# Optimization experiments

Measured on AMD Instinct MI355X. Metric: run time of the kernel, lower is better.

Reference implementation:

```python
import jax, jax.numpy as jnp
from jax import lax

D_MODEL = 2048
BATCH = 2
SEQ = 4096
DEPTH = 1
DEC_BATCH = 8
DEC_SEQ = 4
PAST_LEN = 16384

HEAD_DIM = 128
MIX_WIDTH = D_MODEL
CONV_CH = D_MODEL // 4
ATTN_WIDTH = MIX_WIDTH - CONV_CH
N_ATTN_HEADS = ATTN_WIDTH // HEAD_DIM
DILATION_GROUPS = ((128, 1), (512, 4), (2048, 16))
HEADS_PER_GROUP = N_ATTN_HEADS // len(DILATION_GROUPS)
CONV_K = 31
FFN_HIDDEN = ((8 * D_MODEL + 2) // 3 + 255) // 256 * 256
ROPE_THETA = 10000.0
DEEPNORM_ALPHA = (2.0 * DEPTH) ** 0.25
DEEPNORM_BETA = (8.0 * DEPTH) ** -0.25
LN_EPS = 1e-5
Q_BLOCK = 128
ATTN_SCALE = HEAD_DIM ** -0.5
W_IN_COLS = 3 * ATTN_WIDTH + 2 * CONV_CH
SPLITS = (ATTN_WIDTH, 2 * ATTN_WIDTH, 3 * ATTN_WIDTH, 3 * ATTN_WIDTH + CONV_CH)


def _layer_norm(x, g, b):
    xf = x.astype(jnp.float32)
    mu = jnp.mean(xf, axis=-1, keepdims=True)
    var = jnp.mean(jnp.square(xf - mu), axis=-1, keepdims=True)
    return ((xf - mu) * lax.rsqrt(var + LN_EPS) * g.astype(jnp.float32) + b.astype(jnp.float32)).astype(x.dtype)


def _rope(x, pos):
    half = HEAD_DIM // 2
    inv = ROPE_THETA ** (-jnp.arange(half, dtype=jnp.float32) / half)
    ang = pos.astype(jnp.float32)[:, None] * inv[None, :]
    cos = jnp.cos(ang)[:, None, :]
    sin = jnp.sin(ang)[:, None, :]
    x1 = x[..., :half].astype(jnp.float32)
    x2 = x[..., half:].astype(jnp.float32)
    return jnp.concatenate([x1 * cos - x2 * sin, x2 * cos + x1 * sin], axis=-1).astype(x.dtype)


def _attend(s, v, spec):
    m = jnp.max(s, axis=-1, keepdims=True)
    e = jnp.exp(s - m)
    den = jnp.sum(e, axis=-1, keepdims=True)
    out = jnp.einsum(spec, (e / den).astype(v.dtype), v)
    lse = (m + jnp.log(den))[..., 0]
    return out, lse


def _dilated_prompt(q, k, v, window, dilation):
    B, S, H, Dh = q.shape
    L = S // dilation
    nk = window // dilation
    n_blk = -(-L // Q_BLOCK)
    Lp = n_blk * Q_BLOCK

    def to_classes(t):
        return t.reshape(B, L, dilation, H, Dh).transpose(0, 2, 1, 3, 4)

    qb = jnp.pad(to_classes(q), ((0, 0), (0, 0), (0, Lp - L), (0, 0), (0, 0)))
    qb = qb.reshape(B, dilation, n_blk, Q_BLOCK, H, Dh)
    kpad = ((0, 0), (0, 0), (nk, Lp - L), (0, 0), (0, 0))
    kc = jnp.pad(to_classes(k), kpad)
    vc = jnp.pad(to_classes(v), kpad)
    blk = jnp.arange(n_blk)[:, None]
    idx = blk * Q_BLOCK + jnp.arange(Q_BLOCK + nk)[None, :]
    kb = kc[:, :, idx]
    vb = vc[:, :, idx]
    s = jnp.einsum('brnqhe,brnkhe->brnhqk', qb, kb).astype(jnp.float32) * ATTN_SCALE
    qq = jnp.arange(Q_BLOCK)[:, None]
    kk = jnp.arange(Q_BLOCK + nk)[None, :]
    dist = qq - kk + nk
    kidx = blk[:, :, None] * Q_BLOCK + kk[None] - nk
    valid = (dist >= 0)[None] & (dist <= nk)[None] & (kidx >= 0)
    s = jnp.where(valid[None, None, :, None], s, -jnp.inf)
    out, lse = _attend(s, vb, 'brnhqk,brnkhe->brnqhe')
    out = out.reshape(B, dilation, Lp, H, Dh)[:, :, :L].transpose(0, 2, 1, 3, 4).reshape(B, S, H, Dh)
    lse = lse.transpose(0, 1, 2, 4, 3).reshape(B, dilation, Lp, H)[:, :, :L]
    lse = lse.transpose(0, 2, 1, 3).reshape(B, S, H)
    return out, lse


def _dilated_sample(q, k_hist, v_hist, window, dilation):
    B, T, H, Dh = q.shape
    buf = k_hist.shape[1] - T
    nk = window // dilation
    idx = buf + jnp.arange(T)[:, None] - dilation * jnp.arange(nk + 1)[None, :]
    valid = idx >= 0
    idx = jnp.maximum(idx, 0)
    kg = k_hist[:, idx]
    vg = v_hist[:, idx]
    s = jnp.einsum('bthe,btjhe->bhtj', q, kg).astype(jnp.float32) * ATTN_SCALE
    s = jnp.where(valid[None, None], s, -jnp.inf)
    out, lse = _attend(s, vg, 'bhtj,btjhe->bthe')
    return out, lse.transpose(0, 2, 1)


def _layer(x, pos, kv_bufs, conv_buf, w_in, w_out, conv_w, conv_b, conv_ln_g, conv_ln_b,
           ln1_g, ln1_b, w_gate, w_up, w_down, ln2_g, ln2_b):
    B, T, _ = x.shape
    h = jnp.einsum('btd,de->bte', x, w_in)
    q, k, v, a, g = jnp.split(h, SPLITS, axis=-1)
    q = _rope(q.reshape(B, T, N_ATTN_HEADS, HEAD_DIM), pos)
    k = _rope(k.reshape(B, T, N_ATTN_HEADS, HEAD_DIM), pos)
    v = v.reshape(B, T, N_ATTN_HEADS, HEAD_DIM)

    outs, lses, new_kv = [], [], []
    for gi, (window, dilation) in enumerate(DILATION_GROUPS):
        hs = slice(gi * HEADS_PER_GROUP, (gi + 1) * HEADS_PER_GROUP)
        qg, kg, vg = q[:, :, hs], k[:, :, hs], v[:, :, hs]
        kv_new = jnp.stack([kg, vg], axis=2)
        if kv_bufs is None:
            o, l = _dilated_prompt(qg, kg, vg, window, dilation)
            keep = min(window, T)
            new_kv.append(kv_new[:, T - keep:])
        else:
            kv_hist = jnp.concatenate([kv_bufs[gi], kv_new], axis=1)
            o, l = _dilated_sample(qg, kv_hist[:, :, 0], kv_hist[:, :, 1], window, dilation)
            new_kv.append(kv_hist[:, T:])
        outs.append(o)
        lses.append(l)
    alpha = jax.nn.softmax(jnp.stack(lses, axis=0), axis=0)
    attn = jnp.concatenate([o * alpha[i][..., None].astype(o.dtype) for i, o in enumerate(outs)], axis=2)
    attn = attn.reshape(B, T, ATTN_WIDTH)

    u = a * jax.nn.sigmoid(g)
    if conv_buf is None:
        conv_buf = jnp.zeros((B, CONV_K - 1, CONV_CH), u.dtype)
    u_hist = jnp.concatenate([conv_buf, u], axis=1)
    c = lax.conv_general_dilated(u_hist, conv_w[:, None, :].astype(u.dtype), (1,), 'VALID',
                                 dimension_numbers=('NWC', 'WIO', 'NWC'),
                                 feature_group_count=CONV_CH) + conv_b
    c = jax.nn.silu(_layer_norm(c, conv_ln_g, conv_ln_b))
    new_conv = u_hist[:, -(CONV_K - 1):]

    mix = jnp.einsum('bte,ed->btd', jnp.concatenate([attn, c], axis=-1), w_out)
    x1 = _layer_norm(DEEPNORM_ALPHA * x + mix, ln1_g, ln1_b)
    f = jax.nn.silu(jnp.einsum('btd,df->btf', x1, w_gate)) * jnp.einsum('btd,df->btf', x1, w_up)
    f = jnp.einsum('btf,fd->btd', f, w_down)
    x2 = _layer_norm(DEEPNORM_ALPHA * x1 + f, ln2_g, ln2_b)
    return x2, new_kv, new_conv


def setup_inputs(seed: int = 0) -> dict:
    key = jax.random.key(seed)
    ks = jax.random.split(key, 20)
    f32 = jnp.float32
    nrm = lambda k, shape: jax.random.normal(k, shape, f32)
    bufs = [min(w, PAST_LEN) for (w, _) in DILATION_GROUPS]
    kv_shape = lambda n: (DEPTH, DEC_BATCH, n, 2, HEADS_PER_GROUP, HEAD_DIM)
    col_scale = jnp.concatenate([jnp.ones((2 * ATTN_WIDTH,), f32),
                                 jnp.full((ATTN_WIDTH + CONV_CH,), DEEPNORM_BETA, f32),
                                 jnp.ones((CONV_CH,), f32)])
    return {
        'x_prompt': nrm(ks[0], (BATCH, SEQ, D_MODEL)),
        'x_sample': nrm(ks[1], (DEC_BATCH, DEC_SEQ, D_MODEL)),
        'cache_kv_w128': nrm(ks[2], kv_shape(bufs[0])),
        'cache_kv_w512': nrm(ks[3], kv_shape(bufs[1])),
        'cache_kv_w2048': nrm(ks[4], kv_shape(bufs[2])),
        'state_conv': 0.5 * nrm(ks[5], (DEPTH, DEC_BATCH, CONV_K - 1, CONV_CH)),
        'w_in': nrm(ks[6], (DEPTH, D_MODEL, W_IN_COLS)) * D_MODEL ** -0.5 * col_scale,
        'w_out': nrm(ks[7], (DEPTH, MIX_WIDTH, D_MODEL)) * MIX_WIDTH ** -0.5 * DEEPNORM_BETA,
        'conv_w': nrm(ks[8], (DEPTH, CONV_K, CONV_CH)) * CONV_K ** -0.5,
        'conv_b': 0.01 * nrm(ks[9], (DEPTH, CONV_CH)),
        'conv_ln_g': 1.0 + 0.01 * nrm(ks[10], (DEPTH, CONV_CH)),
        'conv_ln_b': 0.01 * nrm(ks[11], (DEPTH, CONV_CH)),
        'ln1_g': 1.0 + 0.01 * nrm(ks[12], (DEPTH, D_MODEL)),
        'ln1_b': 0.01 * nrm(ks[13], (DEPTH, D_MODEL)),
        'w_gate': nrm(ks[14], (DEPTH, D_MODEL, FFN_HIDDEN)) * D_MODEL ** -0.5 * DEEPNORM_BETA,
        'w_up': nrm(ks[15], (DEPTH, D_MODEL, FFN_HIDDEN)) * D_MODEL ** -0.5 * DEEPNORM_BETA,
        'w_down': nrm(ks[16], (DEPTH, FFN_HIDDEN, D_MODEL)) * FFN_HIDDEN ** -0.5 * DEEPNORM_BETA,
        'ln2_g': 1.0 + 0.01 * nrm(ks[17], (DEPTH, D_MODEL)),
        'ln2_b': 0.01 * nrm(ks[18], (DEPTH, D_MODEL)),
    }


def reference(x_prompt, x_sample, cache_kv_w128, cache_kv_w512, cache_kv_w2048, state_conv,
              w_in, w_out, conv_w, conv_b, conv_ln_g, conv_ln_b, ln1_g, ln1_b,
              w_gate, w_up, w_down, ln2_g, ln2_b):
    pos_p = jnp.arange(x_prompt.shape[1], dtype=jnp.int32)
    pos_s = PAST_LEN + jnp.arange(x_sample.shape[1], dtype=jnp.int32)
    xp, xs = x_prompt, x_sample
    kvp = [[], [], []]
    kvs = [[], [], []]
    convp, convs = [], []
    for l in range(DEPTH):
        params = (w_in[l], w_out[l], conv_w[l], conv_b[l], conv_ln_g[l], conv_ln_b[l],
                  ln1_g[l], ln1_b[l], w_gate[l], w_up[l], w_down[l], ln2_g[l], ln2_b[l])
        xp, nkv_p, nconv_p = _layer(xp, pos_p, None, None, *params)
        bufs = (cache_kv_w128[l], cache_kv_w512[l], cache_kv_w2048[l])
        xs, nkv_s, nconv_s = _layer(xs, pos_s, bufs, state_conv[l], *params)
        for gi in range(len(DILATION_GROUPS)):
            kvp[gi].append(nkv_p[gi])
            kvs[gi].append(nkv_s[gi])
        convp.append(nconv_p)
        convs.append(nconv_s)
    y_prompt, y_sample = xp, xs
    new_kv_w128_prompt = jnp.stack(kvp[0], axis=0)
    new_kv_w512_prompt = jnp.stack(kvp[1], axis=0)
    new_kv_w2048_prompt = jnp.stack(kvp[2], axis=0)
    new_conv_prompt = jnp.stack(convp, axis=0)
    new_kv_w128_sample = jnp.stack(kvs[0], axis=0)
    new_kv_w512_sample = jnp.stack(kvs[1], axis=0)
    new_kv_w2048_sample = jnp.stack(kvs[2], axis=0)
    new_conv_sample = jnp.stack(convs, axis=0)
    return (y_prompt, y_sample, new_kv_w128_prompt, new_kv_w512_prompt, new_kv_w2048_prompt, new_conv_prompt,
            new_kv_w128_sample, new_kv_w512_sample, new_kv_w2048_sample, new_conv_sample)
```

## Files before the change

kernel.hip:

```cpp
#include <hip/hip_runtime.h>
#include <hip/hip_cooperative_groups.h>
#include <cstdio>
namespace cg = cooperative_groups;

#define LAS __attribute__((address_space(3)))
typedef unsigned short bf16_t;
typedef short bf16x8 __attribute__((ext_vector_type(8)));
typedef short bf16x4 __attribute__((ext_vector_type(4)));
typedef float f32x4 __attribute__((ext_vector_type(4)));
typedef unsigned u32x4 __attribute__((ext_vector_type(4)));
typedef unsigned u32x2 __attribute__((ext_vector_type(2)));

constexpr int DM = 2048, SEQ = 4096, MP = 8192, MS = 32, MT = MP + MS, MPAD = 8448;
constexpr int AW = 1536, CCH = 512, NIN = 5632, FH = 5632;
constexpr float ALPHA = 1.189207115002721f;
constexpr float LN_EPS = 1e-5f;
constexpr float QSCALE = 0.08838834764831845f * 1.4426950408889634f;

constexpr size_t O_KVP0 = (size_t)MT * DM;
constexpr size_t O_KVP1 = O_KVP0 + 2 * 128 * 1024;
constexpr size_t O_KVP2 = O_KVP1 + 2 * 512 * 1024;
constexpr size_t O_CONVP = O_KVP2 + 2 * 2048 * 1024;
constexpr size_t O_KVS0 = O_CONVP + 2 * 30 * 512;
constexpr size_t O_KVS1 = O_KVS0 + 8 * 128 * 1024;
// ... 92 lines not shown
            const unsigned tg = og / nx;
            if (og + 1u == (tg + 1u) * nx) xb_add(&bar[XB_TOPGEN], 1u);
            else XB_SPIN(xb_ld(&bar[XB_TOPGEN]) == tg, bar);
            __builtin_amdgcn_fence(__ATOMIC_ACQUIRE, "agent");
            xb_add(&bar[XB_XGEN(b.x)], 1u);
            asm volatile("s_waitcnt vmcnt(0)" ::: "memory");
        } else {
            XB_SPIN(xb_ld(&bar[XB_XGEN(b.x)]) == gen, bar);
            __builtin_amdgcn_fence(__ATOMIC_ACQUIRE, "agent");
            asm volatile("s_waitcnt vmcnt(0)" ::: "memory");
        }
    }
    __syncthreads();
}

constexpr int BM = 256, BK = 64, HALF = 128, HTB = HALF * BK * 2, STAGE_BYTES = 8 * HTB, NXCD = 8, WGM = 8;
__device__ __forceinline__ int lds_byte(int r, int c) { const int st = (r >> 4) * 2 + (c >> 5), rr = r & 15, cc = c & 31, ob = rr * 64 + cc * 2; return st * 1024 + (ob ^ (((ob >> 9) & 1) << 5)); }
__device__ __forceinline__ void stage_rc(int b, int& R, int& C) { const int st = b / 1024, sb = b % 1024, swz = sb ^ (((sb >> 9) & 1) << 5); R = (st >> 1) * 16 + swz / 64; C = (st & 1) * 32 + (swz % 64) / 2; }
struct Unit { int pm, pn; };
struct Gemm { const bf16_t* A; const bf16_t* Bt; int M, N, K; };
struct StaticOrder {
    int nM, nN, nwg, G, c;
    __device__ void init(int M, int N, int G_, int c_) { nM = M / BM; nN = N / BM; nwg = nM * nN; G = G_; c = c_; }
    __device__ bool next(int i, Unit& u) const {
        const long L = (long)i * G + c; if (L >= nwg) return false;
        int wgid = (int)L; { const int q = nwg / NXCD, r = nwg % NXCD, xcd = wgid % NXCD, off = wgid / NXCD; wgid = (xcd < r ? xcd * (q + 1) : r * (q + 1) + (xcd - r) * q) + off; }
        const int nig = WGM * nN, gid = wgid / nig, fm = gid * WGM, gsz = (nM - fm) < WGM ? (nM - fm) : WGM;
        u.pm = fm + ((wgid % nig) % gsz); u.pn = (wgid % nig) / gsz; return true;
    }
};

template <class Epi>
__device__ __forceinline__ void gemm_phase(LAS unsigned char* lds, const Gemm g, const StaticOrder& S, const Epi& E) {
    const int tid = threadIdx.x, wid = __builtin_amdgcn_readfirstlane(tid >> 6), lane = tid & 63, wr = wid >> 2, wc = wid & 3, fr = lane & 15, fq = lane >> 4;
    const int K = g.K, nt = K / BK;
    unsigned voffA[2];
#pragma unroll
    for (int i = 0; i < 2; ++i) { int R, C; stage_rc(tid * 16 + i * 8192, R, C); voffA[i] = (unsigned)(R * K + C) * 2u; }
    const size_t kstep = (size_t)(BK * 2);
    const size_t hstep = (size_t)HALF * K * 2;
    const size_t tstep = 2 * hstep;
    const unsigned ldsw = (unsigned)wid * 1024u;
    const int aoff = lds_byte(wr * 64 + fr, fq * 8), boff = lds_byte(wc * 32 + fr, fq * 8);
#define PG8_SA(b, h) (((b) * 2 + (h)) * HTB)
#define PG8_SB(b, h) ((4 + (b) * 2 + (h)) * HTB)
#define PG8_STAGE(bufoff, gbase, voff) do { _Pragma("unroll") for (int _i = 0; _i < 2; ++_i) \
        __builtin_amdgcn_global_load_lds((const unsigned*)((const char*)(gbase) + (voff)[_i]), (LAS unsigned*)(lds + (bufoff) + ldsw + _i * 8192), 16, 0, 0); } while (0)
#define PG8_LDA(dst, b, h) do { _Pragma("unroll") for (int m = 0; m < 4; ++m) _Pragma("unroll") for (int k = 0; k < 2; ++k) dst[m][k] = *(const LAS bf16x8*)(lds + PG8_SA(b, h) + aoff + m * 2048 + k * 1024); } while (0)
#define PG8_LDB(dst, b, h) do { _Pragma("unroll") for (int n = 0; n < 2; ++n) _Pragma("unroll") for (int k = 0; k < 2; ++k) dst[n][k] = *(const LAS bf16x8*)(lds + PG8_SB(b, h) + boff + n * 2048 + k * 1024); } while (0)
#define PG8_MMA(ai, bj, At, Bt) do { __builtin_amdgcn_s_setprio(1); _Pragma("unroll") for (int m = 0; m < 4; ++m) _Pragma("unroll") for (int n = 0; n < 2; ++n) _Pragma("unroll") for (int k = 0; k < 2; ++k) \
        acc[ai][bj][m][n] = __builtin_amdgcn_mfma_f32_16x16x32_bf16(Bt[n][k], At[m][k], acc[ai][bj][m][n], 0, 0, 0); __builtin_amdgcn_s_setprio(0); } while (0)
#define PG8_WAIT_V(n) asm volatile("s_waitcnt vmcnt(" #n ")" ::: "memory")
#define PG8_WAIT_L(n) asm volatile("s_waitcnt lgkmcnt(" #n ")" ::: "memory")
#define PG8_BAR __builtin_amdgcn_s_barrier()
#define PG8_SCHED __builtin_amdgcn_sched_barrier(0)
    Unit cur, nxt; int ui = 0;
    if (!S.next(0, cur)) return;
    f32x4 acc[2][2][4][2];
#pragma unroll
    for (int a = 0; a < 2; ++a)
#pragma unroll
        for (int b = 0; b < 2; ++b)
#pragma unroll
            for (int m = 0; m < 4; ++m)
#pragma unroll
                for (int n = 0; n < 2; ++n) acc[a][b][m][n] = (f32x4){0.f, 0.f, 0.f, 0.f};
    bf16x8 At[4][2], B0[2][2], B1[2][2];
// ... 48 lines not shown
#undef PG8_STAGE
#undef PG8_LDA
#undef PG8_LDB
#undef PG8_MMA
#undef PG8_WAIT_V
#undef PG8_WAIT_L
#undef PG8_BAR
#undef PG8_SCHED
}

__device__ __forceinline__ float* kv_out_ptr(float* out, int r, int gi, bool& ok) {
    const int keep = 128 << (2 * gi);
    ok = false;
    if (r < MP) {
        const int b = r >> 12, t = r & 4095;
        if (t < SEQ - keep) return out;
        ok = true;
        const size_t base = gi == 0 ? O_KVP0 : (gi == 1 ? O_KVP1 : O_KVP2);
        return out + base + ((size_t)(b * keep + t - (SEQ - keep))) * 1024;
    }
    if (r < MT) {
        const int b = (r - MP) >> 2, t = (r - MP) & 3;
        ok = true;
        const size_t base = gi == 0 ? O_KVS0 : (gi == 1 ? O_KVS1 : O_KVS2);
        return out + base + ((size_t)(b * keep + keep - 4 + t)) * 1024;
    }
    return out;
}

struct EpiIn {
    bf16_t *Qb, *Kb, *Vb; float* U; const float* rope; float* out;
    __device__ __forceinline__ void operator()(const f32x4 (&acc)[2][2][4][2], const Unit& u, int wr, int wc, int fr, int fq) const {
        const int pn = u.pn;
#pragma unroll
        for (int ai = 0; ai < 2; ++ai)
#pragma unroll
            for (int m = 0; m < 4; ++m) {
                const int r = u.pm * 256 + ai * 128 + wr * 64 + m * 16 + fr;
                if (pn < 12) {
                    const int pidx = r < MP ? (r & 4095) : (r < MT ? 4096 + ((r - MP) & 3) : 0);
                    const f32x4* rp = (const f32x4*)(rope + ((size_t)pidx * 64 + 16 * wc + 4 * fq) * 2);
                    const f32x4 cs0 = rp[0], cs1 = rp[1];
                    const f32x4 c = {cs0[0], cs0[2], cs1[0], cs1[2]}, s = {cs0[1], cs0[3], cs1[1], cs1[3]};
                    const int col = 16 * wc + 4 * fq;
#pragma unroll
                    for (int bj = 0; bj < 2; ++bj) {
                        const f32x4 x1 = acc[ai][bj][m][0], x2 = acc[ai][bj][m][1];
                        f32x4 o1 = x1 * c - x2 * s, o2 = x2 * c + x1 * s;
                        const int hq = 2 * pn + bj;
                        if (pn < 6) {
                            o1 = o1 * QSCALE; o2 = o2 * QSCALE;
                            bf16_t* dst = Qb + (size_t)r * AW + hq * 128 + col;
                            *(u32x2*)dst = pack4(o1); *(u32x2*)(dst + 64) = pack4(o2);
                        } else {
                            const int hk = hq - 12;
                            bf16_t* dst = Kb + (size_t)r * AW + hk * 128 + col;
                            *(u32x2*)dst = pack4(o1); *(u32x2*)(dst + 64) = pack4(o2);
                            bool ok; float* o = kv_out_ptr(out, r, hk >> 2, ok);
                            if (ok) { o += (hk & 3) * 128 + col; *(f32x4*)o = o1; *(f32x4*)(o + 64) = o2; }
                        }
                    }
                } else if (pn < 18) {
                    const int col = 32 * wc + 8 * fq;
#pragma unroll
                    for (int bj = 0; bj < 2; ++bj) {
                        const int hv = 2 * (pn - 12) + bj;
                        const f32x4 v0 = acc[ai][bj][m][0], v1 = acc[ai][bj][m][1];
                        *(u32x4*)(Vb + (size_t)r * AW + hv * 128 + col) = pack8(v0, v1);
                        bool ok; float* o = kv_out_ptr(out, r, hv >> 2, ok);
                        if (ok) { o += 512 + (hv & 3) * 128 + col; *(f32x4*)o = v0; *(f32x4*)(o + 4) = v1; }
                    }
                } else {
                    const int ch = 128 * (pn - 18) + 32 * wc + 8 * fq;
                    f32x4 u0, u1;
#pragma unroll
                    for (int e = 0; e < 4; ++e) { u0[e] = acc[ai][0][m][0][e] * fast_sigmoid(acc[ai][1][m][0][e]); u1[e] = acc[ai][0][m][1][e] * fast_sigmoid(acc[ai][1][m][1][e]); }
                    float* up = U + (size_t)r * CCH + ch;
                    *(f32x4*)up = u0; *(f32x4*)(up + 4) = u1;
                    float* o = nullptr;
                    if (r < MP) { const int b = r >> 12, t = r & 4095; if (t >= SEQ - 30) o = out + O_CONVP + ((size_t)(b * 30 + t - (SEQ - 30))) * CCH + ch; }
                    else if (r < MT) { const int b = (r - MP) >> 2, t = (r - MP) & 3; o = out + O_CONVS + ((size_t)(b * 30 + 26 + t)) * CCH + ch; }
                    if (o) { *(f32x4*)o = u0; *(f32x4*)(o + 4) = u1; }
                }
            }
    }
};
struct EpiOut {
    const bf16_t* Xb; bf16_t* Z;
    __device__ __forceinline__ void operator()(const f32x4 (&acc)[2][2][4][2], const Unit& u, int wr, int wc, int fr, int fq) const {
#pragma unroll
        for (int ai = 0; ai < 2; ++ai)
#pragma unroll
            for (int m = 0; m < 4; ++m) {
                const int r = u.pm * 256 + ai * 128 + wr * 64 + m * 16 + fr;
#pragma unroll
                for (int bj = 0; bj < 2; ++bj) {
                    const size_t o = (size_t)r * DM + u.pn * 256 + bj * 128 + wc * 32 + 8 * fq;
                    const u32x4 xv = *(const u32x4*)(Xb + o);
                    f32x4 z0, z1;
#pragma unroll
                    for (int k = 0; k < 2; ++k) { z0[2 * k] = __uint_as_float(xv[k] << 16); z0[2 * k + 1] = __uint_as_float(xv[k] & 0xffff0000u); z1[2 * k] = __uint_as_float(xv[2 + k] << 16); z1[2 * k + 1] = __uint_as_float(xv[2 + k] & 0xffff0000u); }
                    *(u32x4*)(Z + o) = pack8(z0 * ALPHA + acc[ai][bj][m][0], z1 * ALPHA + acc[ai][bj][m][1]);
                }
            }
    }
};
struct EpiGU {
    bf16_t* H;
    __device__ __forceinline__ void operator()(const f32x4 (&acc)[2][2][4][2], const Unit& u, int wr, int wc, int fr, int fq) const {
#pragma unroll
        for (int ai = 0; ai < 2; ++ai)
#pragma unroll
            for (int m = 0; m < 4; ++m) {
                const int r = u.pm * 256 + ai * 128 + wr * 64 + m * 16 + fr;
                const int col = 128 * u.pn + 32 * wc + 8 * fq;
                f32x4 h0, h1;
#pragma unroll
// ... 45 lines not shown
__device__ __forceinline__ void skinny_gemm(LAS unsigned char* lds, const bf16_t* A, const bf16_t* Bt, const bf16_t* resid, void* dst) {
    constexpr int K = 8 * 32 * KSTEPS;
    const int tid = threadIdx.x, w = tid >> 6, lane = tid & 63, fr = lane & 15, fq = lane >> 4;
    for (int item = blockIdx.x; item < 256; item += gridDim.x) {
        const int rh = item & 1, cb = item >> 1;
        const bf16_t* ap = A + (size_t)(rh * 16 + fr) * K + w * (32 * KSTEPS) + 8 * fq;
        const bf16_t* bp = Bt + (size_t)(cb * 16 + fr) * K + w * (32 * KSTEPS) + 8 * fq;
        f32x4 acc = {0.f, 0.f, 0.f, 0.f};
#pragma unroll (KSTEPS > 11 ? 11 : KSTEPS)
        for (int s = 0; s < KSTEPS; ++s) { const bf16x8 a = *(const bf16x8*)(ap + 32 * s), bb = *(const bf16x8*)(bp + 32 * s); acc = __builtin_amdgcn_mfma_f32_16x16x32_bf16(bb, a, acc, 0, 0, 0); }
        *(LAS f32x4*)(lds + (w * 64 + lane) * 16) = acc;
        __syncthreads();
        if (w == 0) {
            f32x4 sum = *(const LAS f32x4*)(lds + lane * 16);
#pragma unroll
            for (int ww = 1; ww < 8; ++ww) sum = sum + *(const LAS f32x4*)(lds + (ww * 64 + lane) * 16);
            const int slot = cb * 16 + 4 * fq, col = (slot & ~31) + perm8(slot & 31);
            const size_t o = (size_t)(rh * 16 + fr) * DM + col;
            const u32x2 xv = *(const u32x2*)(resid + o);
            f32x4 z; z[0] = __uint_as_float(xv[0] << 16); z[1] = __uint_as_float(xv[0] & 0xffff0000u); z[2] = __uint_as_float(xv[1] << 16); z[3] = __uint_as_float(xv[1] & 0xffff0000u);
            z = z * ALPHA + sum;
            if (DST_BF16) *(u32x2*)((bf16_t*)dst + o) = pack4(z); else *(f32x4*)((float*)dst + o) = z;
        }
        __syncthreads();
    }
}

__device__ __forceinline__ int src_col_in(int np) {
    const int pn = np >> 8, bj = (np >> 7) & 1, s = np & 127;
    if (pn < 12) { const int wc = s >> 5, n = (s >> 4) & 1, q4 = s & 15; return (2 * pn + bj) * 128 + 64 * n + 16 * wc + q4; }
    if (pn < 18) return (2 * pn + bj) * 128 + (s & ~31) + perm8(s & 31);
    return (bj ? 5120 : 4608) + 128 * (pn - 18) + (s & ~31) + perm8(s & 31);
}
__device__ __forceinline__ void cvt_unit(const float* W, int ldw, int K, int srccol, bf16_t* Bt, int nrow, int k0, int oct) {
    const float* src = W + (size_t)(k0 + 8 * oct) * ldw + srccol;
    f32x4 v[8];
#pragma unroll
    for (int j = 0; j < 8; ++j) v[j] = __builtin_nontemporal_load((const f32x4*)(src + (size_t)j * ldw));
#pragma unroll
    for (int e = 0; e < 4; ++e) {
        u32x4 o; o.x = cvt_pk_bf16(v[0][e], v[1][e]); o.y = cvt_pk_bf16(v[2][e], v[3][e]); o.z = cvt_pk_bf16(v[4][e], v[5][e]); o.w = cvt_pk_bf16(v[6][e], v[7][e]);
        *(u32x4*)(Bt + (size_t)(nrow + e) * K + k0 + 8 * oct) = o;
    }
}
constexpr int NB_IN = NIN / 32, NB_OUT = DM / 32, NB_GU = 2 * FH / 32, NB_D = DM / 32;
constexpr int U_IN = NB_IN * (DM / 64), U_OUT = NB_OUT * (DM / 64), U_GU = NB_GU * (DM / 64), U_D = NB_D * (FH / 64);
__device__ __forceinline__ void cvt_range(const Params& p, int u0, int u1, int gw, int NW) {
    unsigned char* ws = p.ws;
    const int lane = threadIdx.x & 63, grp = lane >> 3, oct = lane & 7;
    for (int it = u0 + gw; it < u1; it += NW) {
        int r = it;
        if (r < U_IN) { const int nb = r % NB_IN, kb = r / NB_IN, np = nb * 32 + 4 * grp; cvt_unit(p.w_in, NIN, DM, src_col_in(np), (bf16_t*)(ws + WS_WIN), np, kb * 64, oct); continue; }
        r -= U_IN;
        if (r < U_OUT) { const int nb = r % NB_OUT, kb = r / NB_OUT, np = nb * 32 + 4 * grp; cvt_unit(p.w_out, DM, DM, (np & ~31) + perm8(np & 31), (bf16_t*)(ws + WS_WOUT), np, kb * 64, oct); continue; }
        r -= U_OUT;
        if (r < U_GU) { const int nb = r % NB_GU, kb = r / NB_GU, np = nb * 32 + 4 * grp, pn = np >> 8, bj = (np >> 7) & 1, sl = np & 127;
            cvt_unit(bj ? p.w_up : p.w_gate, FH, DM, 128 * pn + (sl & ~31) + perm8(sl & 31), (bf16_t*)(ws + WS_WGU), np, kb * 64, oct); continue; }
        r -= U_GU;
        { const int nb = r % NB_D, kb = r / NB_D, np = nb * 32 + 4 * grp; cvt_unit(p.w_down, DM, FH, (np & ~31) + perm8(np & 31), (bf16_t*)(ws + WS_WD), np, kb * 64, oct); }
    }
}
__device__ __forceinline__ void copy_rows(const f32x4* src, f32x4* dst, size_t per_b, size_t bstride, size_t soff, size_t gt, size_t gs) {
    const size_t n = 8 * per_b;
    for (size_t i0 = gt; i0 < n; i0 += 8 * gs) {
        f32x4 v[8];
#pragma unroll
        for (int u = 0; u < 8; ++u) { const size_t i = i0 + (size_t)u * gs; if (i < n) { const size_t b = i / per_b, o = i - b * per_b; v[u] = __builtin_nontemporal_load(src + b * bstride + soff + o); } }
#pragma unroll
        for (int u = 0; u < 8; ++u) { const size_t i = i0 + (size_t)u * gs; if (i < n) { const size_t b = i / per_b, o = i - b * per_b; __builtin_nontemporal_store(v[u], dst + b * bstride + o); } }
    }
}
__device__ __forceinline__ void copy_caches(const Params& p, size_t gt, size_t gs) {
    copy_rows((const f32x4*)p.c2, (f32x4*)(p.out + O_KVS2), (size_t)(2048 - 4) * 256, (size_t)2048 * 256, 4 * 256, gt, gs);
    copy_rows((const f32x4*)p.c1, (f32x4*)(p.out + O_KVS1), (size_t)(512 - 4) * 256, (size_t)512 * 256, 4 * 256, gt, gs);
    copy_rows((const f32x4*)p.c0, (f32x4*)(p.out + O_KVS0), (size_t)(128 - 4) * 256, (size_t)128 * 256, 4 * 256, gt, gs);
    copy_rows((const f32x4*)p.sconv, (f32x4*)(p.out + O_CONVS), (size_t)26 * 128, (size_t)30 * 128, 4 * 128, gt, gs);
}
__device__ __forceinline__ void phase_convert(const Params& p, LAS unsigned char* lds) {
    const int tid = threadIdx.x, G = gridDim.x, bid = blockIdx.x;
    unsigned char* ws = p.ws;
    { bf16_t* Xb = (bf16_t*)(ws + WS_XB);
      for (size_t i = (size_t)bid * 512 + tid; i < (size_t)MT * DM / 8; i += (size_t)G * 512) {
          const size_t e = i * 8; const float* src = e < (size_t)MP * DM ? p.xp + e : p.xs + (e - (size_t)MP * DM);
          const f32x4 a = __builtin_nontemporal_load((const f32x4*)src), b = __builtin_nontemporal_load((const f32x4*)(src + 4));
          *(u32x4*)(Xb + e) = pack8(a, b); } }
    { float* rope = (float*)(ws + WS_ROPE);
      for (int i = bid * 512 + tid; i < 4100 * 64; i += G * 512) {
          const int pr = i >> 6, k = i & 63; const double pos = pr < 4096 ? (double)pr : (double)(16384 + pr - 4096);
          const double inv = exp2(-(double)k * (13.287712379549449 / 64.0));
          double sn, cs; sincos(pos * inv, &sn, &cs);
          rope[2 * i] = (float)cs; rope[2 * i + 1] = (float)sn; } }
    { const int gw = bid * 8 + (tid >> 6), NW = G * 8;
      cvt_range(p, 0, U_IN, gw, NW);
      cvt_range(p, U_IN + U_OUT, U_IN + U_OUT + U_GU, gw, NW); }
}

constexpr int MIXPROBE = 0;
__device__ __forceinline__ unsigned off_b(unsigned row, unsigned ch) { return 256u * row + 16u * (ch ^ (((row & 3) << 2) | ((row >> 2) & 3))); }

struct APItem { int b, d, rcls, n, head; };
__device__ __forceinline__ APItem ap_decode(int item) {
    APItem I; const int blk = item & 31, hs = (item >> 5) & 3, g = (item >> 7) % 3; I.b = item / 384;
    const int dsh = 2 * g; I.d = 1 << dsh; I.rcls = blk & (I.d - 1); I.n = blk >> dsh; I.head = g * 4 + hs; return I;
}
__device__ __forceinline__ void ap_load(const Params& p, const APItem& I, u32x4 (&kv)[8], u32x4 (&vv)[8]) {
    const int tid = threadIdx.x, ch = tid & 15, r0 = tid >> 4;
    const bf16_t* Kb = (const bf16_t*)(p.ws + WS_K); const bf16_t* Vb = (const bf16_t*)(p.ws + WS_V);
#pragma unroll
    for (int i = 0; i < 8; ++i) {
        const int row = r0 + 32 * i, j = 128 * (I.n - 1) + row;
        kv[i] = (u32x4){0u, 0u, 0u, 0u}; vv[i] = kv[i];
        if (j >= 0) { const size_t gi = ((size_t)(I.b * SEQ + j * I.d + I.rcls)) * AW + I.head * 128 + ch * 8; kv[i] = *(const u32x4*)(Kb + gi); vv[i] = *(const u32x4*)(Vb + gi); }
    }
}
__device__ __forceinline__ void attn_prompt_loop(const Params& p, LAS unsigned char* lds, int n_items) {
    const int tid = threadIdx.x, w = tid >> 6, lane = tid & 63, fr = lane & 15, fq = lane >> 4, G = gridDim.x;
    bf16_t* AO = (bf16_t*)(p.ws + WS_AO); float* LSE = (float*)(p.ws + WS_LSE);
    const bool xl = (G == 256);
    int rho = 0;
    int it = xl ? ((int)(blockIdx.x & 7)) * 32 + (int)(blockIdx.x >> 3) : (int)blockIdx.x;
    if (it >= n_items) return;
    u32x4 kv[8], vv[8];
    APItem I = ap_decode(it);
    ap_load(p, I, kv, vv);
    const bf16_t* Qb = (const bf16_t*)(p.ws + WS_Q);
    for (;;) {
        {
// ... 150 lines not shown
    LAS float* ct = (LAS float*)lds;
#pragma unroll
    for (int t = 0; t < 32; ++t) ct[t * CCH + ch] = acc[t];
    __syncthreads();
    {
        const int w = tid >> 6, lane = tid & 63;
        bf16_t* AO = (bf16_t*)(p.ws + WS_AO);
        const int ntok = samp ? 4 : 32;
        for (int tt = 0; tt < 4; ++tt) {
            const int t = 4 * w + tt;
            if (t < ntok) {
                float x[8]; float sm = 0.f;
#pragma unroll
                for (int i = 0; i < 8; ++i) { x[i] = ct[t * CCH + lane + 64 * i]; sm += x[i]; }
                const float mean = wave_sum(sm) * (1.0f / CCH); float s2 = 0.f;
#pragma unroll
                for (int i = 0; i < 8; ++i) { x[i] -= mean; s2 += x[i] * x[i]; }
                const float rstd = rsqrtf(wave_sum(s2) * (1.0f / CCH) + LN_EPS);
                const size_t row = samp ? (size_t)MP + b * 4 + t : (size_t)b * SEQ + t0 + t;
#pragma unroll
                for (int i = 0; i < 8; ++i) { const int c = lane + 64 * i; float y = x[i] * rstd * p.cln_g[c] + p.cln_b[c]; y = y * fast_sigmoid(y);
                    AO[row * DM + AW + c] = (bf16_t)(cvt_pk_bf16(y, 0.f) & 0xffffu); }
            }
        }
    }
    __syncthreads();
}

__device__ __forceinline__ void phase_mixers(const Params& p, LAS unsigned char* lds) {
    constexpr int N_AP = 2 * 3 * 4 * 32, N_AS = 8 * 12, N_CV = 256 + 8;
    const int G = gridDim.x;
    attn_prompt_loop(p, lds, N_AP);
    for (int it = (blockIdx.x + N_AS) % G; it < N_AS; it += G) attn_sample_item(p, lds, it);
    if constexpr (MIXPROBE == 2) { for (int it = (blockIdx.x + N_AS) % G; it < N_AS; it += G) attn_sample_item(p, lds, it); }

}

__device__ __forceinline__ void phase_alpha(const Params& p) {
    bf16_t* AO = (bf16_t*)(p.ws + WS_AO); const float* LSE = (const float*)(p.ws + WS_LSE);
    for (size_t i = (size_t)blockIdx.x * 512 + threadIdx.x; i < (size_t)MT * 12 * 16; i += (size_t)gridDim.x * 512) {
        const int c = (int)(i & 15), s = (int)((i >> 4) % 12); const size_t row = i / 192;
        const int g = s >> 2, hs = s & 3;
        const float l0 = LSE[row * 12 + hs], l1 = LSE[row * 12 + 4 + hs], l2 = LSE[row * 12 + 8 + hs];
        const float mx = fmaxf(l0, fmaxf(l1, l2));
        const float e0 = __builtin_amdgcn_exp2f(l0 - mx), e1 = __builtin_amdgcn_exp2f(l1 - mx), e2 = __builtin_amdgcn_exp2f(l2 - mx);
        const float al = (g == 0 ? e0 : (g == 1 ? e1 : e2)) / (e0 + e1 + e2);
        u32x4* ptr = (u32x4*)(AO + row * DM + s * 128 + c * 8);
        u32x4 v = *ptr;
#pragma unroll
        for (int k = 0; k < 4; ++k) { const float lo = __uint_as_float(v[k] << 16) * al, hi = __uint_as_float(v[k] & 0xffff0000u) * al; v[k] = cvt_pk_bf16(lo, hi); }
        *ptr = v;
    }
}

__device__ __forceinline__ void phase_ln(const float* src, float* dstf, bf16_t* dstb, const float* gam, const float* bet) {
    const int lane = threadIdx.x & 63, gw = blockIdx.x * 8 + (threadIdx.x >> 6), NW = gridDim.x * 8;
    f32x4 gv[8], bv[8];
#pragma unroll
    for (int j = 0; j < 8; ++j) { gv[j] = *(const f32x4*)(gam + 4 * lane + 256 * j); bv[j] = *(const f32x4*)(bet + 4 * lane + 256 * j); }
    for (int r = gw; r < MT; r += NW) {
        const float* xr = src + (size_t)r * DM + 4 * lane;
        f32x4 v[8]; float sm = 0.f;
#pragma unroll
        for (int j = 0; j < 8; ++j) { v[j] = *(const f32x4*)(xr + 256 * j); sm += (v[j][0] + v[j][1]) + (v[j][2] + v[j][3]); }
        const float mean = wave_sum(sm) * (1.0f / DM); float s2 = 0.f;
#pragma unroll
        for (int j = 0; j < 8; ++j) { v[j] = v[j] - mean; s2 += (v[j][0] * v[j][0] + v[j][1] * v[j][1]) + (v[j][2] * v[j][2] + v[j][3] * v[j][3]); }
        const float rstd = rsqrtf(wave_sum(s2) * (1.0f / DM) + LN_EPS);
#pragma unroll
        for (int j = 0; j < 8; ++j) {
            const f32x4 y = v[j] * rstd * gv[j] + bv[j];
            if (dstf) *(f32x4*)(dstf + (size_t)r * DM + 4 * lane + 256 * j) = y;
            if (dstb) *(u32x2*)(dstb + (size_t)r * DM + 4 * lane + 256 * j) = pack4(y);
        }
    }
}

__device__ __forceinline__ void phase_ln_bf16(bf16_t* X, float* yout, const float* gam, const float* bet) {
    const int lane = threadIdx.x & 63, gw = blockIdx.x * 8 + (threadIdx.x >> 6), NW = gridDim.x * 8;
    for (int r = gw; r < MT; r += NW) {
        bf16_t* xr = X + (size_t)r * DM + 8 * lane;
        float v[32]; float sm = 0.f;
#pragma unroll
        for (int j = 0; j < 4; ++j) { const u32x4 q = *(const u32x4*)(xr + 512 * j);
#pragma unroll
            for (int k = 0; k < 4; ++k) { v[8 * j + 2 * k] = __uint_as_float(q[k] << 16); v[8 * j + 2 * k + 1] = __uint_as_float(q[k] & 0xffff0000u); sm += v[8 * j + 2 * k] + v[8 * j + 2 * k + 1]; } }
        const float mean = wave_sum(sm) * (1.0f / DM); float s2 = 0.f;
#pragma unroll
        for (int i = 0; i < 32; ++i) { v[i] -= mean; s2 += v[i] * v[i]; }
        const float rstd = rsqrtf(wave_sum(s2) * (1.0f / DM) + LN_EPS);
#pragma unroll
        for (int j = 0; j < 4; ++j) {
            const f32x4 g0 = *(const f32x4*)(gam + 8 * lane + 512 * j), g1 = *(const f32x4*)(gam + 8 * lane + 512 * j + 4), b0 = *(const f32x4*)(bet + 8 * lane + 512 * j), b1 = *(const f32x4*)(bet + 8 * lane + 512 * j + 4);
            f32x4 y0, y1;
#pragma unroll
            for (int k = 0; k < 4; ++k) { y0[k] = v[8 * j + k] * rstd * g0[k] + b0[k]; y1[k] = v[8 * j + 4 + k] * rstd * g1[k] + b1[k]; }
            if (yout) { float* yr = yout + (size_t)r * DM + 8 * lane + 512 * j; __builtin_nontemporal_store(y0, (f32x4*)yr); __builtin_nontemporal_store(y1, (f32x4*)(yr + 4)); }
            else *(u32x4*)(xr + 512 * j) = pack8(y0, y1);
        }
    }
}

constexpr int REP0 = 1, REP2 = 1, REPG = 1, PROBE_NULLGU = 0, REPMASK = 0, NSYNC_PROBE = 0;
template <int MASK>
__global__ void __launch_bounds__(512, 2) fwd_kernel(Params p) {
    extern __shared__ __attribute__((aligned(16))) unsigned char shm[];
    LAS unsigned char* lds = (LAS unsigned char*)shm;
    unsigned char* ws = p.ws;
    __shared__ uint4 xb_words;
    if (threadIdx.x == 0) xb_words = make_uint4(0u, 0u, 0u, 0u);
    __syncthreads();
    const XcdBarrier xb = xcd_barrier_post((unsigned*)(ws + WS_BAR), (volatile LAS unsigned*)&xb_words);
    if (p.out == nullptr) cg::this_grid().sync();
#define GSYNC() xcd_barrier(xb)
#define PH(k) if constexpr ((MASK >> (k)) & 1)
#define SYNC(k) if constexpr (((MASK >> (k)) & 1) && (MASK & ((1 << (k)) - 1))) GSYNC();
    PH(0) for (int rep = 0; rep < REP0; ++rep) { phase_convert(p, lds); if (rep + 1 < REP0) GSYNC(); }
    SYNC(1)
    PH(1) { Gemm g{(const bf16_t*)(ws + WS_XB), (const bf16_t*)(ws + WS_WIN), MPAD, NIN, DM}; StaticOrder S; S.init(MPAD, NIN, gridDim.x, blockIdx.x);
            EpiIn E{(bf16_t*)(ws + WS_Q), (bf16_t*)(ws + WS_K), (bf16_t*)(ws + WS_V), (float*)(ws + WS_U), (const float*)(ws + WS_ROPE), p.out};
            gemm_phase(lds, g, S, E); if constexpr ((REPMASK >> 1) & 1) { GSYNC(); gemm_phase(lds, g, S, E); }
            { const int ntile = (MPAD / 256) * (NIN / 256), G = gridDim.x, full = ntile % G;
              if (full != 0 && (int)blockIdx.x >= full) { const int gw = ((int)blockIdx.x - full) * 8 + (threadIdx.x >> 6), NW = (G - full) * 8;
                  cvt_range(p, U_IN, U_IN + U_OUT, gw, NW); cvt_range(p, U_IN + U_OUT + U_GU, U_IN + U_OUT + U_GU + U_D, gw, NW); }
              else if (full == 0) { const int gw = blockIdx.x * 8 + (threadIdx.x >> 6), NW = G * 8; cvt_range(p, U_IN, U_IN + U_OUT, gw, NW); cvt_range(p, U_IN + U_OUT + U_GU, U_IN + U_OUT + U_GU + U_D, gw, NW); } } }
    SYNC(2)
    PH(2) { phase_mixers(p, lds); if constexpr (REP2 == 2) { GSYNC(); phase_mixers(p, lds); } }
    SYNC(3)
    PH(3) { for (int it = blockIdx.x; it < 256 + 8; it += gridDim.x) conv_item(p, lds, it); phase_alpha(p); }
    SYNC(4)
    PH(4) { skinny_gemm<8, true>(lds, (const bf16_t*)(ws + WS_AO) + (size_t)MP * DM, (const bf16_t*)(ws + WS_WOUT), (const bf16_t*)(ws + WS_XB) + (size_t)MP * DM, (bf16_t*)(ws + WS_Z1) + (size_t)MP * DM);
// ... 60 lines not shown
```

Measured before the change: 994.6 us.

## Batch loads across elementwise phases and move gate/up weight conversion into attention tail

Several memory-bound phases (input bf16 conversion, weight conversion, alpha rescale, bf16 LayerNorm) now issue loads for multiple independent items before doing any compute or stores. The goal is more memory-level parallelism per wave. The rope table loads in the input-projection epilogue are hoisted ahead of their use. Conversion of the gate/up weights moves out of the prologue and runs on blocks left idle after the sample-attention items, overlapping it with attention. In exchange the batched loops raise register pressure, and the relocated conversion depends on the later phase ordering and grid size.

```diff
diff --git a/kernel.hip b/kernel.hip
--- a/kernel.hip
+++ b/kernel.hip
@@ -148,7 +148,8 @@
 
 template <class Epi>
 __device__ __forceinline__ void gemm_phase(LAS unsigned char* lds, const Gemm g, const StaticOrder& S, const Epi& E) {
-    const int tid = threadIdx.x, wid = __builtin_amdgcn_readfirstlane(tid >> 6), lane = tid & 63, wr = wid >> 2, wc = wid & 3, fr = lane & 15, fq = lane >> 4;
+    int tid = threadIdx.x; asm volatile("" : "+v"(tid));
+    const int wid = __builtin_amdgcn_readfirstlane(tid >> 6), lane = tid & 63, wr = wid >> 2, wc = wid & 3, fr = lane & 15, fq = lane >> 4;
     const int K = g.K, nt = K / BK;
     unsigned voffA[2];
 #pragma unroll
@@ -263,21 +264,28 @@
     bf16_t *Qb, *Kb, *Vb; float* U; const float* rope; float* out;
     __device__ __forceinline__ void operator()(const f32x4 (&acc)[2][2][4][2], const Unit& u, int wr, int wc, int fr, int fq) const {
         const int pn = u.pn;
-#pragma unroll
-        for (int ai = 0; ai < 2; ++ai)
-#pragma unroll
-            for (int m = 0; m < 4; ++m) {
-                const int r = u.pm * 256 + ai * 128 + wr * 64 + m * 16 + fr;
-                if (pn < 12) {
+        const int rbase = u.pm * 256 + wr * 64 + fr;
+        if (pn < 12) {
+            const int col = 16 * wc + 4 * fq;
+#pragma unroll
+            for (int ai = 0; ai < 2; ++ai) {
+                f32x4 cs[4][2];
+#pragma unroll
+                for (int m = 0; m < 4; ++m) {
+                    const int r = rbase + ai * 128 + m * 16;
                     const int pidx = r < MP ? (r & 4095) : (r < MT ? 4096 + ((r - MP) & 3) : 0);
                     const f32x4* rp = (const f32x4*)(rope + ((size_t)pidx * 64 + 16 * wc + 4 * fq) * 2);
-                    const f32x4 cs0 = rp[0], cs1 = rp[1];
-                    const f32x4 c = {cs0[0], cs0[2], cs1[0], cs1[2]}, s = {cs0[1], cs0[3], cs1[1], cs1[3]};
-                    const int col = 16 * wc + 4 * fq;
+                    cs[m][0] = rp[0]; cs[m][1] = rp[1];
+                }
+#pragma unroll
+                for (int m = 0; m < 4; ++m) {
+                    const int r = rbase + ai * 128 + m * 16;
+                    const f32x4 cs0 = cs[m][0], cs1 = cs[m][1];
+                    const f32x4 c = {cs0[0], cs0[2], cs1[0], cs1[2]}, sn = {cs0[1], cs0[3], cs1[1], cs1[3]};
 #pragma unroll
                     for (int bj = 0; bj < 2; ++bj) {
                         const f32x4 x1 = acc[ai][bj][m][0], x2 = acc[ai][bj][m][1];
-                        f32x4 o1 = x1 * c - x2 * s, o2 = x2 * c + x1 * s;
+                        f32x4 o1 = x1 * c - x2 * sn, o2 = x2 * c + x1 * sn;
                         const int hq = 2 * pn + bj;
                         if (pn < 6) {
                             o1 = o1 * QSCALE; o2 = o2 * QSCALE;
@@ -291,8 +299,15 @@
                             if (ok) { o += (hk & 3) * 128 + col; *(f32x4*)o = o1; *(f32x4*)(o + 64) = o2; }
                         }
                     }
-                } else if (pn < 18) {
-                    const int col = 32 * wc + 8 * fq;
+                }
+            }
+        } else if (pn < 18) {
+            const int col = 32 * wc + 8 * fq;
+#pragma unroll
+            for (int ai = 0; ai < 2; ++ai)
+#pragma unroll
+                for (int m = 0; m < 4; ++m) {
+                    const int r = rbase + ai * 128 + m * 16;
 #pragma unroll
                     for (int bj = 0; bj < 2; ++bj) {
                         const int hv = 2 * (pn - 12) + bj;
@@ -301,8 +316,14 @@
                         bool ok; float* o = kv_out_ptr(out, r, hv >> 2, ok);
                         if (ok) { o += 512 + (hv & 3) * 128 + col; *(f32x4*)o = v0; *(f32x4*)(o + 4) = v1; }
                     }
-                } else {
-                    const int ch = 128 * (pn - 18) + 32 * wc + 8 * fq;
+                }
+        } else {
+            const int ch = 128 * (pn - 18) + 32 * wc + 8 * fq;
+#pragma unroll
+            for (int ai = 0; ai < 2; ++ai)
+#pragma unroll
+                for (int m = 0; m < 4; ++m) {
+                    const int r = rbase + ai * 128 + m * 16;
                     f32x4 u0, u1;
 #pragma unroll
                     for (int e = 0; e < 4; ++e) { u0[e] = acc[ai][0][m][0][e] * fast_sigmoid(acc[ai][1][m][0][e]); u1[e] = acc[ai][0][m][1][e] * fast_sigmoid(acc[ai][1][m][1][e]); }
@@ -313,7 +334,7 @@
                     else if (r < MT) { const int b = (r - MP) >> 2, t = (r - MP) & 3; o = out + O_CONVS + ((size_t)(b * 30 + 26 + t)) * CCH + ch; }
                     if (o) { *(f32x4*)o = u0; *(f32x4*)(o + 4) = u1; }
                 }
-            }
+        }
     }
 };
 struct EpiOut {
@@ -425,32 +446,41 @@
     if (pn < 18) return (2 * pn + bj) * 128 + (s & ~31) + perm8(s & 31);
     return (bj ? 5120 : 4608) + 128 * (pn - 18) + (s & ~31) + perm8(s & 31);
 }
-__device__ __forceinline__ void cvt_unit(const float* W, int ldw, int K, int srccol, bf16_t* Bt, int nrow, int k0, int oct) {
-    const float* src = W + (size_t)(k0 + 8 * oct) * ldw + srccol;
-    f32x4 v[8];
-#pragma unroll
-    for (int j = 0; j < 8; ++j) v[j] = __builtin_nontemporal_load((const f32x4*)(src + (size_t)j * ldw));
+struct CvtDesc { const float* src; size_t ldw; bf16_t* dst; size_t K; };
+constexpr int NB_IN = NIN / 32, NB_OUT = DM / 32, NB_GU = 2 * FH / 32, NB_D = DM / 32;
+constexpr int U_IN = NB_IN * (DM / 64), U_OUT = NB_OUT * (DM / 64), U_GU = NB_GU * (DM / 64), U_D = NB_D * (FH / 64);
+__device__ __forceinline__ CvtDesc cvt_decode(const Params& p, int it) {
+    unsigned char* ws = p.ws;
+    const int lane = threadIdx.x & 63, grp = lane >> 3, oct = lane & 7;
+    const float* W; int ldw, K, srccol, np, k0; bf16_t* Bt;
+    int r = it;
+    if (r < U_IN) { const int nb = r % NB_IN, kb = r / NB_IN; np = nb * 32 + 4 * grp; k0 = kb * 64; W = p.w_in; ldw = NIN; K = DM; srccol = src_col_in(np); Bt = (bf16_t*)(ws + WS_WIN); }
+    else if ((r -= U_IN) < U_OUT) { const int nb = r % NB_OUT, kb = r / NB_OUT; np = nb * 32 + 4 * grp; k0 = kb * 64; W = p.w_out; ldw = DM; K = DM; srccol = (np & ~31) + perm8(np & 31); Bt = (bf16_t*)(ws + WS_WOUT); }
+    else if ((r -= U_OUT) < U_GU) { const int nb = r % NB_GU, kb = r / NB_GU; np = nb * 32 + 4 * grp; k0 = kb * 64; const int pn = np >> 8, bj = (np >> 7) & 1, sl = np & 127;
+        W = bj ? p.w_up : p.w_gate; ldw = FH; K = DM; srccol = 128 * pn + (sl & ~31) + perm8(sl & 31); Bt = (bf16_t*)(ws + WS_WGU); }
+    else { r -= U_GU; const int nb = r % NB_D, kb = r / NB_D; np = nb * 32 + 4 * grp; k0 = kb * 64; W = p.w_down; ldw = DM; K = FH; srccol = (np & ~31) + perm8(np & 31); Bt = (bf16_t*)(ws + WS_WD); }
+    CvtDesc d; d.src = W + (size_t)(k0 + 8 * oct) * ldw + srccol; d.ldw = (size_t)ldw; d.dst = Bt + (size_t)np * K + k0 + 8 * oct; d.K = (size_t)K; return d;
+}
+__device__ __forceinline__ void cvt_store(const CvtDesc& d, const f32x4 (&v)[8]) {
 #pragma unroll
     for (int e = 0; e < 4; ++e) {
         u32x4 o; o.x = cvt_pk_bf16(v[0][e], v[1][e]); o.y = cvt_pk_bf16(v[2][e], v[3][e]); o.z = cvt_pk_bf16(v[4][e], v[5][e]); o.w = cvt_pk_bf16(v[6][e], v[7][e]);
-        *(u32x4*)(Bt + (size_t)(nrow + e) * K + k0 + 8 * oct) = o;
-    }
-}
-constexpr int NB_IN = NIN / 32, NB_OUT = DM / 32, NB_GU = 2 * FH / 32, NB_D = DM / 32;
-constexpr int U_IN = NB_IN * (DM / 64), U_OUT = NB_OUT * (DM / 64), U_GU = NB_GU * (DM / 64), U_D = NB_D * (FH / 64);
+        *(u32x4*)(d.dst + (size_t)e * d.K) = o;
+    }
+}
 __device__ __forceinline__ void cvt_range(const Params& p, int u0, int u1, int gw, int NW) {
-    unsigned char* ws = p.ws;
-    const int lane = threadIdx.x & 63, grp = lane >> 3, oct = lane & 7;
-    for (int it = u0 + gw; it < u1; it += NW) {
-        int r = it;
-        if (r < U_IN) { const int nb = r % NB_IN, kb = r / NB_IN, np = nb * 32 + 4 * grp; cvt_unit(p.w_in, NIN, DM, src_col_in(np), (bf16_t*)(ws + WS_WIN), np, kb * 64, oct); continue; }
-        r -= U_IN;
-        if (r < U_OUT) { const int nb = r % NB_OUT, kb = r / NB_OUT, np = nb * 32 + 4 * grp; cvt_unit(p.w_out, DM, DM, (np & ~31) + perm8(np & 31), (bf16_t*)(ws + WS_WOUT), np, kb * 64, oct); continue; }
-        r -= U_OUT;
-        if (r < U_GU) { const int nb = r % NB_GU, kb = r / NB_GU, np = nb * 32 + 4 * grp, pn = np >> 8, bj = (np >> 7) & 1, sl = np & 127;
-            cvt_unit(bj ? p.w_up : p.w_gate, FH, DM, 128 * pn + (sl & ~31) + perm8(sl & 31), (bf16_t*)(ws + WS_WGU), np, kb * 64, oct); continue; }
-        r -= U_GU;
-        { const int nb = r % NB_D, kb = r / NB_D, np = nb * 32 + 4 * grp; cvt_unit(p.w_down, DM, FH, (np & ~31) + perm8(np & 31), (bf16_t*)(ws + WS_WD), np, kb * 64, oct); }
+    for (int it = u0 + gw; it < u1; it += 2 * NW) {
+        const bool two = it + NW < u1;
+        const CvtDesc d0 = cvt_decode(p, it), d1 = cvt_decode(p, two ? it + NW : it);
+        f32x4 v0[8], v1[8];
+#pragma unroll
+        for (int j = 0; j < 8; ++j) v0[j] = __builtin_nontemporal_load((const f32x4*)(d0.src + (size_t)j * d0.ldw));
+        if (two) {
+#pragma unroll
+            for (int j = 0; j < 8; ++j) v1[j] = __builtin_nontemporal_load((const f32x4*)(d1.src + (size_t)j * d1.ldw));
+        }
+        cvt_store(d0, v0);
+        if (two) cvt_store(d1, v1);
     }
 }
 __device__ __forceinline__ void copy_rows(const f32x4* src, f32x4* dst, size_t per_b, size_t bstride, size_t soff, size_t gt, size_t gs) {
@@ -473,10 +503,15 @@
     const int tid = threadIdx.x, G = gridDim.x, bid = blockIdx.x;
     unsigned char* ws = p.ws;
     { bf16_t* Xb = (bf16_t*)(ws + WS_XB);
-      for (size_t i = (size_t)bid * 512 + tid; i < (size_t)MT * DM / 8; i += (size_t)G * 512) {
-          const size_t e = i * 8; const float* src = e < (size_t)MP * DM ? p.xp + e : p.xs + (e - (size_t)MP * DM);
-          const f32x4 a = __builtin_nontemporal_load((const f32x4*)src), b = __builtin_nontemporal_load((const f32x4*)(src + 4));
-          *(u32x4*)(Xb + e) = pack8(a, b); } }
+      const size_t N = (size_t)MT * DM / 8, S = (size_t)G * 512;
+      for (size_t i0 = (size_t)bid * 512 + tid; i0 < N; i0 += 4 * S) {
+          f32x4 a[4], b[4];
+#pragma unroll
+          for (int u = 0; u < 4; ++u) { const size_t i = i0 + u * S; if (i < N) { const size_t e = i * 8; const float* src = e < (size_t)MP * DM ? p.xp + e : p.xs + (e - (size_t)MP * DM);
+              a[u] = __builtin_nontemporal_load((const f32x4*)src); b[u] = __builtin_nontemporal_load((const f32x4*)(src + 4)); } }
+#pragma unroll
+          for (int u = 0; u < 4; ++u) { const size_t i = i0 + u * S; if (i < N) *(u32x4*)(Xb + i * 8) = pack8(a[u], b[u]); }
+      } }
     { float* rope = (float*)(ws + WS_ROPE);
       for (int i = bid * 512 + tid; i < 4100 * 64; i += G * 512) {
           const int pr = i >> 6, k = i & 63; const double pos = pr < 4096 ? (double)pr : (double)(16384 + pr - 4096);
@@ -484,8 +519,7 @@
           double sn, cs; sincos(pos * inv, &sn, &cs);
           rope[2 * i] = (float)cs; rope[2 * i + 1] = (float)sn; } }
     { const int gw = bid * 8 + (tid >> 6), NW = G * 8;
-      cvt_range(p, 0, U_IN, gw, NW);
-      cvt_range(p, U_IN + U_OUT, U_IN + U_OUT + U_GU, gw, NW); }
+      cvt_range(p, 0, U_IN, gw, NW); }
 }
 
 constexpr int MIXPROBE = 0;
@@ -702,24 +736,35 @@
     const int G = gridDim.x;
     attn_prompt_loop(p, lds, N_AP);
     for (int it = (blockIdx.x + N_AS) % G; it < N_AS; it += G) attn_sample_item(p, lds, it);
+    if (G > N_AS) { if ((int)((blockIdx.x + N_AS) % G) >= N_AS) cvt_range(p, U_IN + U_OUT, U_IN + U_OUT + U_GU, (int)blockIdx.x * 8 + (threadIdx.x >> 6), (G - N_AS) * 8); }
+    else cvt_range(p, U_IN + U_OUT, U_IN + U_OUT + U_GU, (int)blockIdx.x * 8 + (threadIdx.x >> 6), G * 8);
     if constexpr (MIXPROBE == 2) { for (int it = (blockIdx.x + N_AS) % G; it < N_AS; it += G) attn_sample_item(p, lds, it); }
 
 }
 
 __device__ __forceinline__ void phase_alpha(const Params& p) {
     bf16_t* AO = (bf16_t*)(p.ws + WS_AO); const float* LSE = (const float*)(p.ws + WS_LSE);
-    for (size_t i = (size_t)blockIdx.x * 512 + threadIdx.x; i < (size_t)MT * 12 * 16; i += (size_t)gridDim.x * 512) {
-        const int c = (int)(i & 15), s = (int)((i >> 4) % 12); const size_t row = i / 192;
-        const int g = s >> 2, hs = s & 3;
-        const float l0 = LSE[row * 12 + hs], l1 = LSE[row * 12 + 4 + hs], l2 = LSE[row * 12 + 8 + hs];
-        const float mx = fmaxf(l0, fmaxf(l1, l2));
-        const float e0 = __builtin_amdgcn_exp2f(l0 - mx), e1 = __builtin_amdgcn_exp2f(l1 - mx), e2 = __builtin_amdgcn_exp2f(l2 - mx);
-        const float al = (g == 0 ? e0 : (g == 1 ? e1 : e2)) / (e0 + e1 + e2);
-        u32x4* ptr = (u32x4*)(AO + row * DM + s * 128 + c * 8);
-        u32x4 v = *ptr;
-#pragma unroll
-        for (int k = 0; k < 4; ++k) { const float lo = __uint_as_float(v[k] << 16) * al, hi = __uint_as_float(v[k] & 0xffff0000u) * al; v[k] = cvt_pk_bf16(lo, hi); }
-        *ptr = v;
+    const size_t N = (size_t)MT * 12 * 16, S = (size_t)gridDim.x * 512;
+    for (size_t i0 = (size_t)blockIdx.x * 512 + threadIdx.x; i0 < N; i0 += 4 * S) {
+        float l0[4], l1[4], l2[4]; u32x4 v[4]; u32x4* ptr[4]; int gq[4];
+#pragma unroll
+        for (int u = 0; u < 4; ++u) {
+            const size_t i = i0 + u * S; const bool ok = i < N; const size_t ii = ok ? i : 0;
+            const int c = (int)(ii & 15), sl = (int)((ii >> 4) % 12); const size_t row = ii / 192;
+            const int hs = sl & 3; gq[u] = ok ? (sl >> 2) : -1;
+            l0[u] = LSE[row * 12 + hs]; l1[u] = LSE[row * 12 + 4 + hs]; l2[u] = LSE[row * 12 + 8 + hs];
+            ptr[u] = (u32x4*)(AO + row * DM + sl * 128 + c * 8); v[u] = *ptr[u];
+        }
+#pragma unroll
+        for (int u = 0; u < 4; ++u) {
+            const float mx = fmaxf(l0[u], fmaxf(l1[u], l2[u]));
+            const float e0 = __builtin_amdgcn_exp2f(l0[u] - mx), e1 = __builtin_amdgcn_exp2f(l1[u] - mx), e2 = __builtin_amdgcn_exp2f(l2[u] - mx);
+            const float al = (gq[u] == 0 ? e0 : (gq[u] == 1 ? e1 : e2)) / (e0 + e1 + e2);
+            u32x4 w = v[u];
+#pragma unroll
+            for (int k = 0; k < 4; ++k) { const float lo = __uint_as_float(w[k] << 16) * al, hi = __uint_as_float(w[k] & 0xffff0000u) * al; w[k] = cvt_pk_bf16(lo, hi); }
+            if (gq[u] >= 0) *ptr[u] = w;
+        }
     }
 }
 
@@ -748,25 +793,36 @@
 
 __device__ __forceinline__ void phase_ln_bf16(bf16_t* X, float* yout, const float* gam, const float* bet) {
     const int lane = threadIdx.x & 63, gw = blockIdx.x * 8 + (threadIdx.x >> 6), NW = gridDim.x * 8;
-    for (int r = gw; r < MT; r += NW) {
-        bf16_t* xr = X + (size_t)r * DM + 8 * lane;
-        float v[32]; float sm = 0.f;
-#pragma unroll
-        for (int j = 0; j < 4; ++j) { const u32x4 q = *(const u32x4*)(xr + 512 * j);
-#pragma unroll
-            for (int k = 0; k < 4; ++k) { v[8 * j + 2 * k] = __uint_as_float(q[k] << 16); v[8 * j + 2 * k + 1] = __uint_as_float(q[k] & 0xffff0000u); sm += v[8 * j + 2 * k] + v[8 * j + 2 * k + 1]; } }
-        const float mean = wave_sum(sm) * (1.0f / DM); float s2 = 0.f;
-#pragma unroll
-        for (int i = 0; i < 32; ++i) { v[i] -= mean; s2 += v[i] * v[i]; }
-        const float rstd = rsqrtf(wave_sum(s2) * (1.0f / DM) + LN_EPS);
-#pragma unroll
-        for (int j = 0; j < 4; ++j) {
-            const f32x4 g0 = *(const f32x4*)(gam + 8 * lane + 512 * j), g1 = *(const f32x4*)(gam + 8 * lane + 512 * j + 4), b0 = *(const f32x4*)(bet + 8 * lane + 512 * j), b1 = *(const f32x4*)(bet + 8 * lane + 512 * j + 4);
-            f32x4 y0, y1;
-#pragma unroll
-            for (int k = 0; k < 4; ++k) { y0[k] = v[8 * j + k] * rstd * g0[k] + b0[k]; y1[k] = v[8 * j + 4 + k] * rstd * g1[k] + b1[k]; }
-            if (yout) { float* yr = yout + (size_t)r * DM + 8 * lane + 512 * j; __builtin_nontemporal_store(y0, (f32x4*)yr); __builtin_nontemporal_store(y1, (f32x4*)(yr + 4)); }
-            else *(u32x4*)(xr + 512 * j) = pack8(y0, y1);
+    for (int r0 = gw; r0 < MT; r0 += 2 * NW) {
+        u32x4 q[2][4];
+#pragma unroll
+        for (int h = 0; h < 2; ++h) { const int r = r0 + h * NW; if (r < MT) {
+#pragma unroll
+            for (int j = 0; j < 4; ++j) q[h][j] = *(const u32x4*)(X + (size_t)r * DM + 8 * lane + 512 * j); } }
+#pragma unroll
+        for (int h = 0; h < 2; ++h) {
+            const int r = r0 + h * NW;
+            if (r < MT) {
+                bf16_t* xr = X + (size_t)r * DM + 8 * lane;
+                float v[32]; float sm = 0.f;
+#pragma unroll
+                for (int j = 0; j < 4; ++j)
+#pragma unroll
+                    for (int k = 0; k < 4; ++k) { v[8 * j + 2 * k] = __uint_as_float(q[h][j][k] << 16); v[8 * j + 2 * k + 1] = __uint_as_float(q[h][j][k] & 0xffff0000u); sm += v[8 * j + 2 * k] + v[8 * j + 2 * k + 1]; }
+                const float mean = wave_sum(sm) * (1.0f / DM); float s2 = 0.f;
+#pragma unroll
+                for (int i = 0; i < 32; ++i) { v[i] -= mean; s2 += v[i] * v[i]; }
+                const float rstd = rsqrtf(wave_sum(s2) * (1.0f / DM) + LN_EPS);
+#pragma unroll
+                for (int j = 0; j < 4; ++j) {
+                    const f32x4 g0 = *(const f32x4*)(gam + 8 * lane + 512 * j), g1 = *(const f32x4*)(gam + 8 * lane + 512 * j + 4), b0 = *(const f32x4*)(bet + 8 * lane + 512 * j), b1 = *(const f32x4*)(bet + 8 * lane + 512 * j + 4);
+                    f32x4 y0, y1;
+#pragma unroll
+                    for (int k = 0; k < 4; ++k) { y0[k] = v[8 * j + k] * rstd * g0[k] + b0[k]; y1[k] = v[8 * j + 4 + k] * rstd * g1[k] + b1[k]; }
+                    if (yout) { float* yr = yout + (size_t)r * DM + 8 * lane + 512 * j; __builtin_nontemporal_store(y0, (f32x4*)yr); __builtin_nontemporal_store(y1, (f32x4*)(yr + 4)); }
+                    else *(u32x4*)(xr + 512 * j) = pack8(y0, y1);
+                }
+            }
         }
     }
 }
```

Result: faster. 973.1 us (-2.2%).
